# Kernel optimization log

Hardware: AMD Instinct MI355X
Metric: run time of the kernel (lower is better)

Reference implementation:

```python
"""Hybrid diffusion / flow-matching backbone block over latent tokens (2 interleaved layers).

Inputs:
  x      (BATCH, SEQ, D_MODEL)      noisy latent tokens, flattened grid (row = t // GRID_W, col = t % GRID_W)
  c      (BATCH, D_MODEL)           per-sample conditioning vector (timestep + pooled condition)
  ctx    (BATCH, CTX_LEN, D_MODEL)  context tokens (un-noised prefix of the same trunk)
  c_ctx  (D_MODEL,)                 learned conditioning vector used for context tokens
  plus per-layer parameters.
Output:
  (BATCH, SEQ, D_MODEL) latent residual stream after DEPTH layers.

Layer i uses token mixer (i mod 2): 0 = bidirectional S5 diagonal state-space layer + GLU,
1 = multi-scale centred pooling mixer (PoolFormer style). Every layer ends with a gated ConvFFN.
Each sub-layer: sandwich RMSNorm (pre and post) with adaLN shift/scale/gate from SiLU(cond).
"""
import math
import jax, jax.numpy as jnp
from jax import lax

D_MODEL = 2048
BATCH = 2
SEQ = 4096
DEPTH = 2

GRID_W = 64
CTX_LEN = 256
N_MIXERS = 2
MIXER_S5 = 0
S5_GROUP = 16
S5_GROUPS = D_MODEL // S5_GROUP
S5_STATE = 64
S5_DT_MIN = 0.001
S5_DT_MAX = 0.1
POOL_WINDOWS = (2, 4, 8, 16)
POOL_GROUPS = len(POOL_WINDOWS)
POOL_CH = D_MODEL // POOL_GROUPS
D_FF = ((8 * D_MODEL // 3 + 255) // 256) * 256
N_MOD = 6
RMS_EPS = 1e-6
POS_BASE = 10000.0
N_S5_LAYERS = (DEPTH + 1) // 2
N_POOL_LAYERS = DEPTH // 2


def _rmsnorm(x, g):
    xf = x.astype(jnp.float32)
    y = xf * lax.rsqrt(jnp.mean(xf * xf, axis=-1, keepdims=True) + RMS_EPS)
    return (y * g.astype(jnp.float32)).astype(x.dtype)


def _modulate(xn, shift, scale):
    return xn * (1 + scale) + shift


def _grid_pos_emb(n_tokens, dim):
    rows = n_tokens // GRID_W
    r, col = jnp.meshgrid(jnp.arange(rows, dtype=jnp.float32),
                          jnp.arange(GRID_W, dtype=jnp.float32), indexing="ij")
    quarter = dim // 4
    omega = 1.0 / (POS_BASE ** (jnp.arange(quarter, dtype=jnp.float32) / quarter))

    def enc(p):
        ang = p.reshape(-1, 1) * omega[None, :]
        return jnp.concatenate([jnp.sin(ang), jnp.cos(ang)], axis=-1)

    return jnp.concatenate([enc(r), enc(col)], axis=-1)


def _ssm_combine(e1, e2):
    a1r, a1i, b1r, b1i = e1
    a2r, a2i, b2r, b2i = e2
    return (a2r * a1r - a2i * a1i,
            a2r * a1i + a2i * a1r,
            a2r * b1r - a2i * b1i + b2r,
            a2r * b1i + a2i * b1r + b2i)


def _s5_discretize(lam_re, lam_im, log_step, b_re, b_im):
    f32 = jnp.float32
    lam_re, lam_im = lam_re.astype(f32), lam_im.astype(f32)
    b_re, b_im = b_re.astype(f32), b_im.astype(f32)
    dt = jnp.exp(log_step.astype(f32))[:, None]
    mag = jnp.exp(lam_re * dt)
    abar_re = mag * jnp.cos(lam_im * dt)
    abar_im = mag * jnp.sin(lam_im * dt)
    nr, ni = abar_re - 1.0, abar_im
    den = lam_re * lam_re + lam_im * lam_im
    fr = (nr * lam_re + ni * lam_im) / den
    fi = (ni * lam_re - nr * lam_im) / den
    bbar_re = fr[..., None] * b_re - fi[..., None] * b_im
    bbar_im = fr[..., None] * b_im + fi[..., None] * b_re
    return abar_re, abar_im, bbar_re, bbar_im


def _s5_states(u_g, abar_re, abar_im, bbar_re, bbar_im, reverse, h0=None):
    b_re = jnp.einsum("blgc,gpc->blgp", u_g, bbar_re)
    b_im = jnp.einsum("blgc,gpc->blgp", u_g, bbar_im)
    if h0 is not None:
        h0_re, h0_im = h0
        first = -1 if reverse else 0
        b_re = b_re.at[:, first].add(abar_re * h0_re - abar_im * h0_im)
        b_im = b_im.at[:, first].add(abar_re * h0_im + abar_im * h0_re)
    a_re = jnp.broadcast_to(abar_re, b_re.shape)
    a_im = jnp.broadcast_to(abar_im, b_im.shape)
    _, _, h_re, h_im = lax.associative_scan(_ssm_combine, (a_re, a_im, b_re, b_im),
                                            reverse=reverse, axis=1)
    return h_re, h_im


def _s5_readout(h_re, h_im, c_re, c_im):
    return (jnp.einsum("blgp,gcp->blgc", h_re, c_re.astype(jnp.float32))
            - jnp.einsum("blgp,gcp->blgc", h_im, c_im.astype(jnp.float32)))


def _s5_glu(y, glu_w, dtype):
    z = jax.nn.gelu(y).astype(dtype)
    val, gate = jnp.split(z @ glu_w, 2, axis=-1)
    return val * jax.nn.sigmoid(gate)


def _s5_mixer(u, u_c, lam_re, lam_im, log_step, b_re, b_im, c_re, c_im, d_skip, glu_w,
              with_ctx_out):
    bsz, n_lat, dim = u.shape
    n_ctx = u_c.shape[1]
    u_g = u.astype(jnp.float32).reshape(bsz, n_lat, S5_GROUPS, S5_GROUP)
    uc_g = u_c.astype(jnp.float32).reshape(bsz, n_ctx, S5_GROUPS, S5_GROUP)
    dsk = d_skip.astype(jnp.float32).reshape(S5_GROUPS, S5_GROUP)
    y = u_g * dsk
    y_c = uc_g * dsk if with_ctx_out else None
    for direction, rev in ((0, False), (1, True)):
        disc = _s5_discretize(lam_re[direction], lam_im[direction], log_step[direction],
                              b_re[direction], b_im[direction])
        hc_re, hc_im = _s5_states(uc_g, *disc, reverse=rev)
        end = 0 if rev else -1
        h_re, h_im = _s5_states(u_g, *disc, reverse=rev, h0=(hc_re[:, end], hc_im[:, end]))
        y = y + _s5_readout(h_re, h_im, c_re[direction], c_im[direction])
        if with_ctx_out:
            y_c = y_c + _s5_readout(hc_re, hc_im, c_re[direction], c_im[direction])
    out = _s5_glu(y.reshape(bsz, n_lat, dim), glu_w, u.dtype)
    out_c = _s5_glu(y_c.reshape(bsz, n_ctx, dim), glu_w, u.dtype) if with_ctx_out else None
    return out, out_c


def _pool_mixer(u, w, scale):
    bsz, n_tok, dim = u.shape
    uf = u.astype(jnp.float32)
    csum = jnp.concatenate([jnp.zeros((bsz, 1, dim), jnp.float32),
                            jnp.cumsum(uf, axis=1)], axis=1)
    t = jnp.arange(n_tok)
    groups = []
    for g, win in enumerate(POOL_WINDOWS):
        lo = jnp.clip(t - win // 2, 0, n_tok - 1)
        hi = jnp.clip(t + win // 2 - 1, 0, n_tok - 1)
        ch = slice(g * POOL_CH, (g + 1) * POOL_CH)
        cs = csum[:, :, ch]
        cnt = (hi - lo + 1).astype(jnp.float32)[None, :, None]
        groups.append((cs[:, hi + 1] - cs[:, lo]) / cnt - uf[:, :, ch])
    p = jnp.stack(groups, axis=2).astype(u.dtype)
    y = jnp.einsum("blgc,gcd->blgd", p, w).reshape(bsz, n_tok, dim)
    return y * scale


def _conv_ffn(u, up, conv, conv_b, down):
    h = u @ up
    hp = jnp.pad(h, ((0, 0), (1, 1), (0, 0)))
    h = hp[:, :-2] * conv[0] + hp[:, 1:-1] * conv[1] + hp[:, 2:] * conv[2] + conv_b
    val, gate = jnp.split(h, 2, axis=-1)
    return (jax.nn.silu(gate) * val) @ down


def setup_inputs(seed: int = 0) -> dict:
    key = jax.random.key(seed)
    ks = jax.random.split(key, 24)
    f32 = jnp.float32
    nrm = lambda k, shp: jax.random.normal(k, shp, f32)
    G, P, C = S5_GROUPS, S5_STATE, S5_GROUP
    s5_lam_re = -0.5 + 0.01 * nrm(ks[5], (N_S5_LAYERS, 2, G, P))
    s5_lam_im = math.pi * jnp.arange(P, dtype=f32) + 0.01 * nrm(ks[6], (N_S5_LAYERS, 2, G, P))
    s5_log_step = jax.random.uniform(ks[7], (N_S5_LAYERS, 2, G), f32,
                                     math.log(S5_DT_MIN), math.log(S5_DT_MAX))
    ffn_conv = 0.3 * nrm(ks[18], (DEPTH, 3, 2 * D_FF))
    ffn_conv = ffn_conv.at[:, 1].add(1.0)
    return {
        "x": nrm(ks[0], (BATCH, SEQ, D_MODEL)),
        "c": nrm(ks[1], (BATCH, D_MODEL)),
        "ctx": nrm(ks[2], (BATCH, CTX_LEN, D_MODEL)),
        "c_ctx": nrm(ks[3], (D_MODEL,)),
        "ada_w": 0.5 * D_MODEL ** -0.5 * nrm(ks[4], (DEPTH, D_MODEL, N_MOD * D_MODEL)),
        "ada_b": 0.01 * nrm(ks[8], (DEPTH, N_MOD * D_MODEL)),
        "norm_g": 1.0 + 0.05 * nrm(ks[9], (DEPTH, 4, D_MODEL)),
        "s5_lam_re": s5_lam_re,
        "s5_lam_im": s5_lam_im,
        "s5_log_step": s5_log_step,
        "s5_b_re": (2 * C) ** -0.5 * nrm(ks[10], (N_S5_LAYERS, 2, G, P, C)),
        "s5_b_im": (2 * C) ** -0.5 * nrm(ks[11], (N_S5_LAYERS, 2, G, P, C)),
        "s5_c_re": P ** -0.5 * nrm(ks[12], (N_S5_LAYERS, 2, G, C, P)),
        "s5_c_im": P ** -0.5 * nrm(ks[13], (N_S5_LAYERS, 2, G, C, P)),
        "s5_d": nrm(ks[14], (N_S5_LAYERS, D_MODEL)),
        "s5_glu_w": D_MODEL ** -0.5 * nrm(ks[15], (N_S5_LAYERS, D_MODEL, 2 * D_MODEL)),
        "pool_w": POOL_CH ** -0.5 * nrm(ks[16], (N_POOL_LAYERS, POOL_GROUPS, POOL_CH, POOL_CH)),
        "pool_scale": 1.0 + 0.1 * nrm(ks[17], (N_POOL_LAYERS, D_MODEL)),
        "ffn_up": D_MODEL ** -0.5 * nrm(ks[19], (DEPTH, D_MODEL, 2 * D_FF)),
        "ffn_conv": ffn_conv,
        "ffn_conv_b": 0.01 * nrm(ks[20], (DEPTH, 2 * D_FF)),
        "ffn_down": D_FF ** -0.5 * nrm(ks[21], (DEPTH, D_FF, D_MODEL)),
    }


def reference(x, c, ctx, c_ctx, ada_w, ada_b, norm_g, s5_lam_re, s5_lam_im, s5_log_step,
              s5_b_re, s5_b_im, s5_c_re, s5_c_im, s5_d, s5_glu_w, pool_w, pool_scale,
              ffn_up, ffn_conv, ffn_conv_b, ffn_down):
    n_lat = x.shape[1]
    x = x + _grid_pos_emb(n_lat, D_MODEL).astype(x.dtype)[None]
    cond = jax.nn.silu(c)
    cond_ctx = jax.nn.silu(c_ctx)
    h_ctx = ctx
    for i in range(DEPTH):
        kind = i % N_MIXERS
        k = i // N_MIXERS
        ctx_read = kind == MIXER_S5
        ctx_later = any(j % N_MIXERS == MIXER_S5 for j in range(i + 1, DEPTH))
        mod = jnp.split((cond @ ada_w[i] + ada_b[i])[:, None, :], N_MOD, axis=-1)
        u = _modulate(_rmsnorm(x, norm_g[i, 0]), mod[0], mod[1])
        if ctx_read or ctx_later:
            mod_c = jnp.split(cond_ctx @ ada_w[i] + ada_b[i], N_MOD)
            u_c = _modulate(_rmsnorm(h_ctx, norm_g[i, 0]), mod_c[0], mod_c[1])
        if kind == MIXER_S5:
            y, y_c = _s5_mixer(u, u_c, s5_lam_re[k], s5_lam_im[k], s5_log_step[k],
                               s5_b_re[k], s5_b_im[k], s5_c_re[k], s5_c_im[k],
                               s5_d[k], s5_glu_w[k], ctx_later)
        else:
            y = _pool_mixer(u, pool_w[k], pool_scale[k])
            y_c = _pool_mixer(u_c, pool_w[k], pool_scale[k]) if ctx_later else None
        x = x + mod[2] * _rmsnorm(y, norm_g[i, 1])
        f = _conv_ffn(_modulate(_rmsnorm(x, norm_g[i, 2]), mod[3], mod[4]),
                      ffn_up[i], ffn_conv[i], ffn_conv_b[i], ffn_down[i])
        x = x + mod[5] * _rmsnorm(f, norm_g[i, 3])
        if ctx_later:
            h_ctx = h_ctx + mod_c[2] * _rmsnorm(y_c, norm_g[i, 1])
            fc = _conv_ffn(_modulate(_rmsnorm(h_ctx, norm_g[i, 2]), mod_c[3], mod_c[4]),
                           ffn_up[i], ffn_conv[i], ffn_conv_b[i], ffn_down[i])
            h_ctx = h_ctx + mod_c[5] * _rmsnorm(fc, norm_g[i, 3])
    return x
```

## Files before the change

### kernel.hip

```cpp
#include <hip/hip_runtime.h>
#include <cstdio>
#include <cstdint>

#ifndef MK_N_LAUNCHES
#define MK_N_LAUNCHES 1
#endif

namespace pg8 {
#define PG8_LAS __attribute__((address_space(3)))
typedef unsigned short bf16_t;
typedef short bf16x8 __attribute__((ext_vector_type(8)));
typedef float f32x4 __attribute__((ext_vector_type(4)));
typedef float f32x16 __attribute__((ext_vector_type(16)));
typedef unsigned u32x4 __attribute__((ext_vector_type(4)));
typedef unsigned u32x2 __attribute__((ext_vector_type(2)));
constexpr int BM = 256, BK = 64, HALF = 128, HTB = HALF * BK * 2  , STAGE_BYTES = 8 * HTB, NXCD = 8, WGM = 8;

__host__ __device__ __forceinline__ int lds_byte(int r, int c) { const int st = (r >> 4) * 2 + (c >> 5), rr = r & 15, cc = c & 31, ob = rr * 64 + cc * 2; return st * 1024 + (ob ^ (((ob >> 9) & 1) << 5)); }
__host__ __device__ __forceinline__ void stage_rc(int b, int& R, int& C) { const int st = b / 1024, sb = b % 1024, swz = sb ^ (((sb >> 9) & 1) << 5); R = (st >> 1) * 16 + swz / 64; C = (st & 1) * 32 + (swz % 64) / 2; }
__host__ __device__ __forceinline__ int perm32(int rho) { const int n = rho >> 4, i = rho & 15; return 8 * (i >> 2) + 4 * n + (i & 3); }

struct Unit { int pm, pn, g; };
struct Gemm { const bf16_t* A; const bf16_t* Bt; int lda, ldb, K; size_t gsA, gsB; };

struct StaticOrder {
    int nM, nN, nwg, G, c;
    __device__ void init(int M, int N, int G_, int c_) { nM = M / BM; nN = N / BM; nwg = nM * nN; G = G_; c = c_; }
    __device__ bool next(int i, Unit& u) const {
        const long L = (long)i * G + c; if (L >= nwg) return false;
        int wgid = (int)L; { const int q = nwg / NXCD, r = nwg % NXCD, xcd = wgid % NXCD, off = wgid / NXCD; wgid = (xcd < r ? xcd * (q + 1) : r * (q + 1) + (xcd - r) * q) + off; }
        const int nig = WGM * nN, gid = wgid / nig, fm = gid * WGM, gsz = (nM - fm) < WGM ? (nM - fm) : WGM;
        u.pm = fm + ((wgid % nig) % gsz); u.pn = (wgid % nig) / gsz; u.g = 0; return true;
    }
};
struct GroupedOrder {
    int nG, nM, nN, G, c;
    __device__ void init(int nG_, int nM_, int nN_, int G_, int c_) { nG = nG_; nM = nM_; nN = nN_; G = G_; c = c_; }
    __device__ bool next(int i, Unit& u) const {
        const long L = (long)i * G + c; if (L >= (long)nG * nM * nN) return false;
        const int per = nM * nN, r = (int)(L % per); u.g = (int)(L / per); u.pn = r / nM; u.pm = r % nM; return true;
    }
};

__device__ __forceinline__ unsigned cvt_pk_bf16(float lo, float hi) { unsigned r; asm volatile("v_cvt_pk_bf16_f32 %0, %1, %2" : "=v"(r) : "v"(lo), "v"(hi)); return r; }
__device__ __forceinline__ float sigmoidf_fast(float x) { return __builtin_amdgcn_rcpf(1.0f + __builtin_amdgcn_exp2f(-1.44269504089f * x)); }
__device__ __forceinline__ float gelu_tanh(float y) { const float z = 0.7978845608f * (y + 0.044715f * y * y * y); return y * sigmoidf_fast(2.0f * z); }

struct EpiF32G {
    static constexpr bool PERM = false;
    float* C; int ldc; size_t gsC;
    __device__ __forceinline__ void operator()(const f32x4 (&acc)[2][2][4][2], const Unit& u, int wr, int wc, int fr, int fq) const {
        const int row0 = u.pm * BM + wr * 64 + fr, col0 = u.pn * BM + wc * 32 + 4 * fq; float* rowp = C + (size_t)u.g * gsC + (size_t)row0 * ldc + col0;
#pragma unroll
        for (int ai = 0; ai < 2; ++ai) {
#pragma unroll
            for (int m = 0; m < 4; ++m) {
#pragma unroll
                for (int bj = 0; bj < 2; ++bj)
#pragma unroll
                    for (int n = 0; n < 2; ++n) *(f32x4*)(rowp + bj * HALF + n * 16) = acc[ai][bj][m][n];
                asm volatile("" : "+v"(rowp)); rowp += (size_t)16 * ldc; }
            rowp += (size_t)64 * ldc; }
    }
};
struct EpiBf16G {
    static constexpr bool PERM = true;
    bf16_t* O; int ldc; size_t gsO;
    __device__ __forceinline__ void operator()(const f32x4 (&acc)[2][2][4][2], const Unit& u, int wr, int wc, int fr, int fq) const {
        const int row0 = u.pm * BM + wr * 64 + fr, col0 = u.pn * BM + wc * 32 + 8 * fq; bf16_t* rowp = O + (size_t)u.g * gsO + (size_t)row0 * ldc + col0;
#pragma unroll
        for (int ai = 0; ai < 2; ++ai) {
#pragma unroll
            for (int m = 0; m < 4; ++m) {
#pragma unroll
                for (int bj = 0; bj < 2; ++bj) { const f32x4 v0 = acc[ai][bj][m][0], v1 = acc[ai][bj][m][1];
                    u32x4 w; w.x = cvt_pk_bf16(v0[0], v0[1]); w.y = cvt_pk_bf16(v0[2], v0[3]); w.z = cvt_pk_bf16(v1[0], v1[1]); w.w = cvt_pk_bf16(v1[2], v1[3]);
                    *(u32x4*)(rowp + bj * HALF) = w; }
                asm volatile("" : "+v"(rowp)); rowp += (size_t)16 * ldc; }
            rowp += (size_t)64 * ldc; }
    }
};
struct EpiGeluZ {
    static constexpr bool PERM = true;
    bf16_t* Z;
    __device__ __forceinline__ void operator()(const f32x4 (&acc)[2][2][4][2], const Unit& u, int wr, int wc, int fr, int fq) const {
        bf16_t* rowp = Z + ((size_t)(u.pm * 4096 + (wr * 64 + fr) * 16 + 2 * wc + (fq >> 1))) * 2048 + u.g * 16 + 8 * (fq & 1);
#pragma unroll
        for (int ai = 0; ai < 2; ++ai) {
#pragma unroll
            for (int m = 0; m < 4; ++m) {
#pragma unroll
                for (int bj = 0; bj < 2; ++bj) {
// ... 232 lines not shown
        if (old + 1u == (gen + 1u) * nloc) {
            __builtin_amdgcn_fence(__ATOMIC_RELEASE, "agent");
            asm volatile("s_waitcnt vmcnt(0)" ::: "memory");
            const unsigned og = xb_add(&bar[XB_TOP], 1u);
            const unsigned tg = og / nx;
            if (og + 1u == (tg + 1u) * nx) xb_add(&bar[XB_TOPGEN], 1u);
            else XB_SPIN(xb_ld(&bar[XB_TOPGEN]) == tg, bar);
            __builtin_amdgcn_fence(__ATOMIC_ACQUIRE, "agent");
            xb_add(&bar[XB_XGEN(b.x)], 1u);
            asm volatile("s_waitcnt vmcnt(0)" ::: "memory");
        } else {
            XB_SPIN(xb_ld(&bar[XB_XGEN(b.x)]) == gen, bar);
            __builtin_amdgcn_fence(__ATOMIC_ACQUIRE, "agent");
            asm volatile("s_waitcnt vmcnt(0)" ::: "memory");
        }
    }
    __syncthreads();
}

struct Args { const float* in[22]; float* out; unsigned char* ws; int ph_lo, ph_hi, li, pad; };
struct Frame {
    LAS unsigned char* lds;
    int tid, lane, wave, vcu, G;
    float* out; unsigned char* ws;
    __device__ __forceinline__ const float* inp(int i) const { return *(const float* LAS*)(lds + PTR_OFF + 8 * i); }
};
enum { I_X = 0, I_C, I_CTX, I_CCTX, I_ADAW, I_ADAB, I_NORMG, I_LAMRE, I_LAMIM, I_LOGSTEP, I_BRE, I_BIM, I_CRE, I_CIM, I_S5D, I_GLUW, I_POOLW, I_POOLS, I_UP, I_CONV, I_CONVB, I_DOWN };

__device__ __forceinline__ float wave_sum(float v) {
#pragma unroll
    for (int o = 1; o < 64; o <<= 1) v += __shfl_xor(v, o);
    return v;
}

__device__ __forceinline__ void sincos_d(double x, double& s, double& c) {
    const double q = __builtin_rint(x * 0.63661977236758134308);
    double r = __builtin_fma(-q, 1.57079632679489655800e+00, x); r = __builtin_fma(-q, 6.12323399573676603587e-17, r);
    const int iq = ((int)q) & 3; const double r2 = r * r;
    double sp = 1.0 / 6227020800.0; sp = sp * r2 - 1.0 / 39916800.0; sp = sp * r2 + 1.0 / 362880.0; sp = sp * r2 - 1.0 / 5040.0; sp = sp * r2 + 1.0 / 120.0; sp = sp * r2 - 1.0 / 6.0; sp = sp * r2 + 1.0; sp *= r;
    double cp = -1.0 / 87178291200.0; cp = cp * r2 + 1.0 / 479001600.0; cp = cp * r2 - 1.0 / 3628800.0; cp = cp * r2 + 1.0 / 40320.0; cp = cp * r2 - 1.0 / 720.0; cp = cp * r2 + 1.0 / 24.0; cp = cp * r2 - 0.5; cp = cp * r2 + 1.0;
    s = (iq == 0) ? sp : (iq == 1) ? cp : (iq == 2) ? -sp : -cp;
    c = (iq == 0) ? cp : (iq == 1) ? -sp : (iq == 2) ? -cp : sp;
}
__device__ __forceinline__ double exp_d(double x) {
    const double n = __builtin_rint(x * 1.44269504088896340736);
    double r = __builtin_fma(-n, 6.93147180369123816490e-01, x); r = __builtin_fma(-n, 1.90821492927058770002e-10, r);
    double p = 1.0 / 479001600.0;
    p = p * r + 1.0 / 39916800.0; p = p * r + 1.0 / 3628800.0; p = p * r + 1.0 / 362880.0; p = p * r + 1.0 / 40320.0; p = p * r + 1.0 / 5040.0; p = p * r + 1.0 / 720.0;
    p = p * r + 1.0 / 120.0; p = p * r + 1.0 / 24.0; p = p * r + 1.0 / 6.0; p = p * r + 0.5; p = p * r + 1.0; p = p * r + 1.0;
    return __builtin_ldexp(p, (int)n);
}

template <int MODE>
__device__ __forceinline__ void p0_transpose_item(const float* W, int K, int N, bf16* WT, LAS float* scr, int item, int lane) {
    const int nblk = N / 32, kb = item / nblk, nb = item % nblk, k0 = 64 * kb, n0 = 32 * nb;
#pragma unroll 8
    for (int i = 0; i < 32; ++i) { const int kk = 2 * i + (lane >> 5); scr[kk * 33 + (lane & 31)] = W[(size_t)(k0 + kk) * N + n0 + (lane & 31)]; }
    LDS_WAIT(); asm volatile("" ::: "memory");
    const int c = lane & 7;
    int r0 = n0;
    if (MODE == 1) { r0 = (n0 < 2048) ? (256 * (n0 >> 7) + (n0 & 127)) : (256 * ((n0 - 2048) >> 7) + 128 + ((n0 - 2048) & 127)); }
#pragma unroll
    for (int j = 0; j < 4; ++j) { const int n = (lane >> 3) + 8 * j; const LAS float* s = scr + (8 * c) * 33 + n;
        v4u o; o.x = pk2(s[0 * 33], s[1 * 33]); o.y = pk2(s[2 * 33], s[3 * 33]); o.z = pk2(s[4 * 33], s[5 * 33]); o.w = pk2(s[6 * 33], s[7 * 33]);
        *(GAS v4u*)(WT + (size_t)(r0 + n) * K + k0 + 8 * c) = o; }
    LDS_WAIT(); asm volatile("" ::: "memory");
}

__device__ __forceinline__ void p0_ada_item(Frame& F, int it) {
    LAS float* cond = (LAS float*)(F.lds);
    LAS float* red = (LAS float*)(F.lds + 24576);
    const int l = it / 384, r = it % 384, s = r / 48, ct = r % 48, k0 = s * 256 + F.wave * 32, n0 = ct * 256;
    const float* W = F.inp(I_ADAW) + (size_t)l * DM * NMODC + (size_t)k0 * NMODC + n0 + 4 * F.lane;
    f32x4 a0 = {0.f, 0.f, 0.f, 0.f}, a1 = a0, a2 = a0;
#pragma unroll 8
    for (int i = 0; i < 32; ++i) { const f32x4 w = *(const GAS f32x4*)(W + (size_t)i * NMODC);
        const float c0 = cond[k0 + i], c1 = cond[2048 + k0 + i], c2 = cond[4096 + k0 + i];
        a0 += w * c0; a1 += w * c1; a2 += w * c2; }
    *(LAS f32x4*)(red + (F.wave * 3 + 0) * 256 + 4 * F.lane) = a0;
    *(LAS f32x4*)(red + (F.wave * 3 + 1) * 256 + 4 * F.lane) = a1;
    *(LAS f32x4*)(red + (F.wave * 3 + 2) * 256 + 4 * F.lane) = a2;
    __syncthreads();
    float* MODP = (float*)(F.ws + WS_MODP);
    for (int o = F.tid; o < 768; o += NTHR) { const int v = o >> 8, col = o & 255; float sum = 0.f;
#pragma unroll
        for (int w = 0; w < 8; ++w) sum += red[(w * 3 + v) * 256 + col];
        MODP[((size_t)(l * 8 + s) * 3 + v) * NMODC + n0 + col] = sum; }
    __syncthreads();
}

__device__ __forceinline__ void p0_s5_item(Frame& F, int g) {
    LAS float* APR = (LAS float*)(F.lds);
    LAS float* API = APR + 2176;
    LAS float* BBR = API + 2176;
    LAS float* BBI = BBR + 2048;
    LAS float* CCR = BBI + 2048;
    LAS float* CCI = CCR + 2048;
    LAS float* KT = CCI + 2048;
    const float* lam_re = F.inp(I_LAMRE); const float* lam_im = F.inp(I_LAMIM); const float* logst = F.inp(I_LOGSTEP);
    for (int idx = F.tid; idx < 2176; idx += NTHR) { const int p = idx & 63, dk = idx >> 6, d = dk / 17, k = dk % 17;
        const double dt = exp_d((double)logst[d * NG + g]); const double lr = (double)lam_re[(d * NG + g) * 64 + p], li = (double)lam_im[(d * NG + g) * 64 + p];
        const double mag = exp_d((double)k * lr * dt); double sn, cs; sincos_d((double)k * li * dt, sn, cs);
        APR[idx] = (float)(mag * cs); API[idx] = (float)(mag * sn); }
    for (int idx = F.tid; idx < 2048; idx += NTHR) { const int c = idx & 15, dp = idx >> 4, d = dp >> 6, p = dp & 63;
        const double dt = exp_d((double)logst[d * NG + g]); const double lr = (double)lam_re[(d * NG + g) * 64 + p], li = (double)lam_im[(d * NG + g) * 64 + p];
        const double mag = exp_d(lr * dt); double sn, cs; sincos_d(li * dt, sn, cs);
        const double nr = mag * cs - 1.0, ni = mag * sn, den = lr * lr + li * li;
        const double fr = (nr * lr + ni * li) / den, fi = (ni * lr - nr * li) / den;
        const size_t bi = ((size_t)(d * NG + g) * 64 + p) * 16 + c; const double br = (double)F.inp(I_BRE)[bi], bim = (double)F.inp(I_BIM)[bi];
        BBR[idx] = (float)(fr * br - fi * bim); BBI[idx] = (float)(fr * bim + fi * br);
        const int cc = idx >> 6, pp = idx & 63;
        const int d2 = cc >> 4, c2 = cc & 15; const size_t ci = ((size_t)(d2 * NG + g) * 16 + c2) * 64 + pp;
        CCR[idx] = F.inp(I_CRE)[ci]; CCI[idx] = F.inp(I_CIM)[ci]; }
    __syncthreads();
    bf16* WIN = (bf16*)(F.ws + WS_WIN) + (size_t)g * 256 * 256;
    for (int q = F.tid; q < 8192; q += NTHR) { const int n = q >> 5, kc = q & 31, d = n >> 7, part = (n >> 6) & 1, p = n & 63, j = kc >> 1, c0 = 8 * (kc & 1);
        const int e = d == 0 ? 15 - j : j; const float ar = APR[(d * 17 + e) * 64 + p], ai = API[(d * 17 + e) * 64 + p];
        float v[8];
#pragma unroll
        for (int x = 0; x < 8; ++x) { const float br = BBR[(d * 64 + p) * 16 + c0 + x], bi = BBI[(d * 64 + p) * 16 + c0 + x]; v[x] = part == 0 ? ar * br - ai * bi : ar * bi + ai * br; }
        v4u o; o.x = pk2(v[0], v[1]); o.y = pk2(v[2], v[3]); o.z = pk2(v[4], v[5]); o.w = pk2(v[6], v[7]);
        *(GAS v4u*)(WIN + (size_t)n * 256 + 8 * kc) = o; }
    for (int idx = F.tid; idx < 8192; idx += NTHR) { const int c = idx & 15, cp = (idx >> 4) & 15, tau = (idx >> 8) & 15, d = idx >> 12; float s = 0.f;
        for (int p = 0; p < 64; ++p) { const float cr = CCR[(d * 16 + cp) * 64 + p], ci = CCI[(d * 16 + cp) * 64 + p], ar = APR[(d * 17 + tau) * 64 + p], ai = API[(d * 17 + tau) * 64 + p];
            const float mr = cr * ar - ci * ai, mi = cr * ai + ci * ar; s += mr * BBR[(d * 64 + p) * 16 + c] - mi * BBI[(d * 64 + p) * 16 + c]; }
        KT[idx] = s; }
    __syncthreads();
    bf16* W2 = (bf16*)(F.ws + WS_W2) + (size_t)g * 256 * 512;
    const float* dsk = F.inp(I_S5D) + g * 16;
    for (int q = F.tid; q < 16384; q += NTHR) { const int n = q >> 6, kc = q & 63, jp = n >> 4, cp = n & 15; float v[8];
        if (kc < 32) { const int d = kc >> 4, part = (kc >> 3) & 1, p0 = 8 * (kc & 7), e = d == 0 ? jp + 1 : 16 - jp;
#pragma unroll
            for (int x = 0; x < 8; ++x) { const int p = p0 + x; const float cr = CCR[(d * 16 + cp) * 64 + p], ci = CCI[(d * 16 + cp) * 64 + p], ar = APR[(d * 17 + e) * 64 + p], ai = API[(d * 17 + e) * 64 + p];
                v[x] = part == 0 ? cr * ar - ci * ai : -(cr * ai + ci * ar); }
        } else { const int j = (kc - 32) >> 1, c0 = 8 * ((kc - 32) & 1);
#pragma unroll
            for (int x = 0; x < 8; ++x) { const int c = c0 + x; float s = 0.f;
                if (j <= jp) s += KT[((0 * 16 + (jp - j)) * 16 + cp) * 16 + c];
                if (j >= jp) s += KT[((1 * 16 + (j - jp)) * 16 + cp) * 16 + c];
                if (j == jp && c == cp) s += dsk[c];
                v[x] = s; } }
        v4u o; o.x = pk2(v[0], v[1]); o.y = pk2(v[2], v[3]); o.z = pk2(v[4], v[5]); o.w = pk2(v[6], v[7]);
        *(GAS v4u*)(W2 + (size_t)n * 512 + 8 * kc) = o; }
    if (F.tid < 128) { const int d = F.tid >> 6, p = F.tid & 63; float* A16 = (float*)(F.ws + WS_A16) + ((size_t)(d * NG + g) * 64 + p) * 2;
        A16[0] = APR[(d * 17 + 16) * 64 + p]; A16[1] = API[(d * 17 + 16) * 64 + p]; }
    __syncthreads();
}

__device__ __forceinline__ void p0_prologue(Frame& F) {
    for (int g = F.vcu; g < NG; g += F.G) p0_s5_item(F, g);
    { LAS float* cond = (LAS float*)(F.lds);
      for (int i = F.tid; i < 3 * DM; i += NTHR) { const float x = i < 2 * DM ? F.inp(I_C)[i] : F.inp(I_CCTX)[i - 2 * DM]; cond[i] = x * sigm(x); }
      __syncthreads();
      for (int it = F.vcu; it < 768; it += F.G) p0_ada_item(F, it); }
    __syncthreads();
    LAS float* scr = (LAS float*)(F.lds + F.wave * 16384);
    const int gw = F.vcu * NWAVES + F.wave, NGW = F.G * NWAVES;
    constexpr int I_G = (DM / 64) * (2 * DM / 32), I_U = (DM / 64) * (DFF2 / 32), I_D = (DFF / 64) * (DM / 32), I_P = (512 / 64) * (512 / 32);
    constexpr int NITEMS = I_G + 2 * I_U + 2 * I_D + 4 * I_P;
    for (int it = gw; it < NITEMS; it += NGW) {
        int r = it;
        if (r < I_G) { p0_transpose_item<1>(F.inp(I_GLUW), DM, 2 * DM, (bf16*)(F.ws + WS_WGLU), scr, r, F.lane); continue; } r -= I_G;
        if (r < 2 * I_U) { const int l = r / I_U; p0_transpose_item<0>(F.inp(I_UP) + (size_t)l * DM * DFF2, DM, DFF2, (bf16*)(F.ws + WS_WUP) + (size_t)l * DFF2 * DM, scr, r % I_U, F.lane); continue; } r -= 2 * I_U;
        if (r < 2 * I_D) { const int l = r / I_D; p0_transpose_item<0>(F.inp(I_DOWN) + (size_t)l * DFF * DM, DFF, DM, (bf16*)(F.ws + WS_WDN) + (size_t)l * DM * DFF, scr, r % I_D, F.lane); continue; } r -= 2 * I_D;
        { const int gi = r / I_P; p0_transpose_item<0>(F.inp(I_POOLW) + (size_t)gi * 512 * 512, 512, 512, (bf16*)(F.ws + WS_WPOOL) + (size_t)gi * 512 * 512, scr, r % I_P, F.lane); }
    }
}

__device__ __forceinline__ void load_mod(Frame& F, int l, int v, int q, LAS float* dst) {
    const float* MODP = (const float*)(F.ws + WS_MODP); const int col = q * DM + 4 * F.tid;
    f32x4 s = *(const GAS f32x4*)(F.inp(I_ADAB) + l * NMODC + col);
#pragma unroll
    for (int sl = 0; sl < 8; ++sl) s += *(const GAS f32x4*)(MODP + ((size_t)(l * 8 + sl) * 3 + v) * NMODC + col);
    *(LAS f32x4*)(dst + 4 * F.tid) = s;
}

constexpr int STG_PITCH = 4112;
__device__ __forceinline__ void p1_rows(Frame& F) {
    LAS float* shiftL = (LAS float*)(F.lds + 98304);
    LAS float* scaleL = shiftL + 2048;
    LAS unsigned char* stg = F.lds;
    const float* g0 = F.inp(I_NORMG);
    int cur_vec = -1;
    for (int unit = F.vcu; unit < 544; unit += F.G) {
        const bool is_ctx = unit >= 512; const int b = is_ctx ? (unit - 512) >> 4 : unit >> 8, blk = is_ctx ? (unit - 512) & 15 : unit & 255;
        const int vec = is_ctx ? 2 : b;
        if (vec != cur_vec) { __syncthreads(); load_mod(F, 0, vec, 0, shiftL); load_mod(F, 0, vec, 1, scaleL); cur_vec = vec; }
        __syncthreads();
#pragma unroll 1
        for (int rr = 0; rr < 2; ++rr) { const int row = F.wave + 8 * rr, t = blk * 16 + row;
            const float* src = is_ctx ? F.inp(I_CTX) + ((size_t)(b * CTX + t)) * DM : F.inp(I_X) + ((size_t)(b * SEQ + t)) * DM;
            f32x4 v[8]; float ss = 0.f;
#pragma unroll
            for (int j = 0; j < 8; ++j) { v[j] = *(const GAS f32x4*)(src + 4 * F.lane + 256 * j); }
            if (!is_ctx) { const float prow = (float)(t >> 6), pcol = (float)(t & 63);
#pragma unroll
                for (int j = 0; j < 8; ++j) { const float pos = j < 4 ? prow : pcol; const bool is_cos = (j & 2) != 0;
#pragma unroll
                    for (int e = 0; e < 4; ++e) { const int i = (4 * F.lane + 256 * j + e) & 511;
                        const float omega = __builtin_amdgcn_exp2f(-(float)i * (13.287712379549449f / 512.0f));
                        const float rev = pos * omega * 0.15915494309189535f;
                        v[j][e] += is_cos ? __builtin_amdgcn_cosf(rev) : __builtin_amdgcn_sinf(rev); } }
                float* dst = F.out + ((size_t)(b * SEQ + t)) * DM;
#pragma unroll
                for (int j = 0; j < 8; ++j) *(GAS f32x4*)(dst + 4 * F.lane + 256 * j) = v[j]; }
#pragma unroll
            for (int j = 0; j < 8; ++j) ss += (v[j][0] * v[j][0] + v[j][1] * v[j][1]) + (v[j][2] * v[j][2] + v[j][3] * v[j][3]);
            const float rstd = 1.0f / sqrtf(wave_sum(ss) * (1.0f / DM) + RMS_EPS);
#pragma unroll
            for (int j = 0; j < 8; ++j) { const int col = 4 * F.lane + 256 * j; const f32x4 gg = *(const GAS f32x4*)(g0 + col), sc = *(LAS f32x4*)(scaleL + col), sh = *(LAS f32x4*)(shiftL + col);
                const f32x4 u = (v[j] * rstd * gg) * (sc + 1.0f) + sh;
// ... 137 lines not shown
#pragma unroll
        for (int tp = 0; tp < 3; ++tp) { const f32x4 a = *(const GAS f32x4*)(cw + tp * DFF2 + f0), b2 = *(const GAS f32x4*)(cw + tp * DFF2 + f0 + 4), c = *(const GAS f32x4*)(cw + tp * DFF2 + DFF + f0), d = *(const GAS f32x4*)(cw + tp * DFF2 + DFF + f0 + 4);
#pragma unroll
            for (int e = 0; e < 4; ++e) { kv[tp][e] = a[e]; kv[tp][4 + e] = b2[e]; kg[tp][e] = c[e]; kg[tp][4 + e] = d[e]; } }
        { const f32x4 a = *(const GAS f32x4*)(cb + f0), b2 = *(const GAS f32x4*)(cb + f0 + 4), c = *(const GAS f32x4*)(cb + DFF + f0), d = *(const GAS f32x4*)(cb + DFF + f0 + 4);
#pragma unroll
            for (int e = 0; e < 4; ++e) { bv[e] = a[e]; bv[4 + e] = b2[e]; bg[e] = c[e]; bg[4 + e] = d[e]; } }
        float pv[8], pg[8], cv[8], cg[8], nv[8], ng[8];
        const bool has_prev = (t0 & (SEQ - 1)) != 0, has_next = ((t0 + 16) & (SEQ - 1)) != 0;
#define LD8(dstv, dstg, trow) do { const v4u _a = *(const GAS v4u*)(H + (size_t)(trow) * DFF2 + f0), _b = *(const GAS v4u*)(H + (size_t)(trow) * DFF2 + DFF + f0); \
            dstv[0] = bf_lo(_a.x); dstv[1] = bf_hi(_a.x); dstv[2] = bf_lo(_a.y); dstv[3] = bf_hi(_a.y); dstv[4] = bf_lo(_a.z); dstv[5] = bf_hi(_a.z); dstv[6] = bf_lo(_a.w); dstv[7] = bf_hi(_a.w); \
            dstg[0] = bf_lo(_b.x); dstg[1] = bf_hi(_b.x); dstg[2] = bf_lo(_b.y); dstg[3] = bf_hi(_b.y); dstg[4] = bf_lo(_b.z); dstg[5] = bf_hi(_b.z); dstg[6] = bf_lo(_b.w); dstg[7] = bf_hi(_b.w); } while (0)
        if (has_prev) LD8(pv, pg, t0 - 1); else {
#pragma unroll
            for (int e = 0; e < 8; ++e) { pv[e] = 0.f; pg[e] = 0.f; } }
        LD8(cv, cg, t0);
#pragma unroll
        for (int i = 0; i < 16; ++i) {
            if (i < 15 || has_next) LD8(nv, ng, t0 + i + 1); else {
#pragma unroll
                for (int e = 0; e < 8; ++e) { nv[e] = 0.f; ng[e] = 0.f; } }
            float o[8];
#pragma unroll
            for (int e = 0; e < 8; ++e) { const float vv = kv[0][e] * pv[e] + kv[1][e] * cv[e] + kv[2][e] * nv[e] + bv[e], gg = kg[0][e] * pg[e] + kg[1][e] * cg[e] + kg[2][e] * ng[e] + bg[e];
                o[e] = gg * sigm(gg) * vv; }
            v4u w; w.x = pk2(o[0], o[1]); w.y = pk2(o[2], o[3]); w.z = pk2(o[4], o[5]); w.w = pk2(o[6], o[7]);
            *(GAS v4u*)(ACT + (size_t)(t0 + i) * DFF + f0) = w;
#pragma unroll
            for (int e = 0; e < 8; ++e) { pv[e] = cv[e]; pg[e] = cg[e]; cv[e] = nv[e]; cg[e] = ng[e]; }
        }
#undef LD8
    }
}

__global__ void __launch_bounds__(NTHR, 2) fwd_kernel(Args args) {
    extern __shared__ __attribute__((aligned(16))) unsigned char lds[];
    Frame F;
    F.lds = (LAS unsigned char*)lds;
    F.tid = threadIdx.x; F.lane = F.tid & 63; F.wave = __builtin_amdgcn_readfirstlane(F.tid >> 6);
    F.G = gridDim.x; { const int bx = blockIdx.x; F.vcu = (F.G % 8 == 0) ? (bx % 8) * (F.G / 8) + bx / 8 : bx; }
    F.out = args.out; F.ws = args.ws;
    volatile LAS unsigned* MISC = (volatile LAS unsigned*)(F.lds + MISC_OFF);
    for (int u = F.tid; u < (LDS_BYTES - LDSCTL_OFF) / 4; u += NTHR) ((LAS unsigned*)(F.lds + LDSCTL_OFF))[u] = 0u;
    __syncthreads();
    if (F.tid < 22) *(const float* LAS*)(F.lds + PTR_OFF + 8 * F.tid) = args.in[F.tid];
    __syncthreads();
    const bool one_launch = (args.ph_hi - args.ph_lo) > 1;
    XcdBarrier bar; bar.bar = (unsigned*)(F.ws + WS_CTL) + CW_BAR; bar.x = 0; bar.st = nullptr;
    if (one_launch) bar = xcd_barrier_post((unsigned*)(F.ws + WS_CTL) + CW_BAR, MISC + 8);
    const int lo = args.ph_lo, hi = args.ph_hi;
#ifndef PH_MASK
#define PH_MASK 0x1ffff
#endif
#define IN(k) ((((PH_MASK) >> (k)) & 1) && lo <= (k) && (k) < hi)
#define FENCE() do { asm volatile("" : "+v"(F.tid)); F.lane = F.tid & 63; { int _w = F.tid >> 6; asm volatile("" : "+v"(_w)); F.wave = __builtin_amdgcn_readfirstlane(_w); } \
        asm volatile("" : "+s"(F.vcu), "+s"(F.G), "+s"(F.ws), "+s"(F.out), "+s"(F.lds)); ring = F.lds + RING_OFF; } while (0)
#define SEAM(k) do { if (IN(k) && IN((k) + 1)) xcd_barrier(bar); FENCE(); } while (0)
    LAS unsigned char* ring = F.lds + RING_OFF;
    FENCE();

    if (IN(0)) { p0_prologue(F); } SEAM(0);
    if (IN(1)) { p1_rows(F); } SEAM(1);
    if (IN(2)) {
        for (int g = F.vcu; g < NG; g += F.G) p2_ctx_small(F, g);
        VM_WAIT(); __syncthreads();
        pg8::Gemm g{(const pg8::bf16_t*)(F.ws + WS_A2) + 256, (const pg8::bf16_t*)(F.ws + WS_WIN), 512, 256, 256, (size_t)512 * 512, (size_t)256 * 256};
        pg8::GroupedOrder S; S.init(NG, 2, 1, F.G, F.vcu);
        pg8::EpiF32G E{(float*)(F.ws + WS_SLOC), 256, (size_t)512 * 256};
        pg8::gemm_phase<pg8::EpiF32G, pg8::GroupedOrder, true, true>(ring, g, S, E, F.tid);
    } SEAM(2);
    if (IN(3)) { p3_scan(F); } SEAM(3);
    if (IN(4)) {
        pg8::Gemm g{(const pg8::bf16_t*)(F.ws + WS_A2), (const pg8::bf16_t*)(F.ws + WS_W2), 512, 512, 512, (size_t)512 * 512, (size_t)256 * 512};
        pg8::GroupedOrder S; S.init(NG, 2, 1, F.G, F.vcu);
        pg8::EpiGeluZ E{(pg8::bf16_t*)(F.ws + WS_UZ)};
        pg8::gemm_phase<pg8::EpiGeluZ, pg8::GroupedOrder, true, true>(ring, g, S, E, F.tid);
    } SEAM(4);
    if (IN(5)) {
        pg8::Gemm g{(const pg8::bf16_t*)(F.ws + WS_UZ), (const pg8::bf16_t*)(F.ws + WS_WGLU), DM, DM, DM, 0, 0};
        pg8::StaticOrder S; S.init(MT, 2 * DM, F.G, (int)blockIdx.x);
        pg8::EpiGlu E{(pg8::bf16_t*)(F.ws + WS_YF), DM};
        pg8::gemm_phase<pg8::EpiGlu, pg8::StaticOrder, true, true>(ring, g, S, E, F.tid);
    } SEAM(5);
    if (IN(6)) { row_phase<0, true>(F, 0, 2, 1, 0, 3, 4, 2); } SEAM(6);
    for (int l = 0; l < 2; ++l) {
        const int pb = l == 0 ? 7 : 13;
        if (IN(pb)) {
            pg8::Gemm g{(const pg8::bf16_t*)(F.ws + WS_UZ), (const pg8::bf16_t*)(F.ws + WS_WUP) + (size_t)l * DFF2 * DM, DM, DM, DM, 0, 0};
            pg8::StaticOrder S; S.init(MT, DFF2, F.G, (int)blockIdx.x);
            pg8::EpiBf16G E{(pg8::bf16_t*)(F.ws + WS_H), DFF2, 0};
            pg8::gemm_phase<pg8::EpiBf16G, pg8::StaticOrder, true, true>(ring, g, S, E, F.tid);
        } SEAM(pb);
        if (IN(pb + 1)) { conv_phase(F, l); } SEAM(pb + 1);
        if (IN(pb + 2)) {
            pg8::Gemm g{(const pg8::bf16_t*)(F.ws + WS_ACT), (const pg8::bf16_t*)(F.ws + WS_WDN) + (size_t)l * DM * DFF, DFF, DFF, DFF, 0, 0};
            pg8::StaticOrder S; S.init(MT, DM, F.G, (int)blockIdx.x);
            pg8::EpiBf16G E{(pg8::bf16_t*)(F.ws + WS_YF), DM, 0};
            pg8::gemm_phase<pg8::EpiBf16G, pg8::StaticOrder, true, true>(ring, g, S, E, F.tid);
        } SEAM(pb + 2);
        if (l == 0) {
            if (IN(10)) { row_phase<0, true>(F, 0, 5, 3, 1, 0, 1, 4); } SEAM(10);
            if (IN(11)) {
                pg8::Gemm g{(const pg8::bf16_t*)(F.ws + WS_UZ), (const pg8::bf16_t*)(F.ws + WS_WPOOL), DM, 512, 512, (size_t)512, (size_t)512 * 512};
                pg8::GroupedOrder S; S.init(4, MT / 256, 2, F.G, F.vcu);
                pg8::EpiBf16G E{(pg8::bf16_t*)(F.ws + WS_YF), DM, (size_t)512};
                pg8::gemm_phase<pg8::EpiBf16G, pg8::GroupedOrder, true, true>(ring, g, S, E, F.tid);
            } SEAM(11);
            if (IN(12)) { row_phase<1, true>(F, 1, 2, 5, 1, 3, 4, 6); } SEAM(12);
        } else {
            if (IN(16)) { row_phase<0, false>(F, 1, 5, 7, 0, 0, 0, 0); }
        }
    }
#undef IN
#undef SEAM
}

extern "C" void kernel_launch(void* const* d_in, const int* in_sizes, int n_in, void* d_out, int out_size, void* d_ws, size_t ws_size, hipStream_t stream) {
    static int grid = 0;
    if (grid == 0) {
        if (n_in != 22 || out_size != MT * DM || ws_size < WS_END) { fprintf(stderr, "kernel_launch: unexpected problem (n_in %d, out %d, ws %zu); nothing launched\n", n_in, out_size, ws_size); grid = -1; return; }
        int dev = 0, cus = 0, per_cu = 0;
        if (hipGetDevice(&dev) != hipSuccess || hipDeviceGetAttribute(&cus, hipDeviceAttributeMultiprocessorCount, dev) != hipSuccess) { grid = -1; return; }
        if (hipFuncSetAttribute((const void*)fwd_kernel, hipFuncAttributeMaxDynamicSharedMemorySize, LDS_BYTES) != hipSuccess) { fprintf(stderr, "kernel_launch: hipFuncSetAttribute failed\n"); grid = -1; return; }
        if (hipOccupancyMaxActiveBlocksPerMultiprocessor(&per_cu, (const void*)fwd_kernel, NTHR, LDS_BYTES) != hipSuccess || per_cu < 1) { fprintf(stderr, "kernel_launch: occupancy query reports %d blocks per CU\n", per_cu); per_cu = 1; }
        (void)hipGetLastError();
        grid = cus;
    }
    if (grid < 0) return;
    if (hipMemsetAsync((char*)d_ws + WS_CTL, 0, CTL_ZERO_BYTES, stream) != hipSuccess) { fprintf(stderr, "kernel_launch: hipMemsetAsync failed\n"); return; }
    Args a{};
    for (int i = 0; i < 22; ++i) a.in[i] = (const float*)d_in[i];
    a.out = (float*)d_out; a.ws = (unsigned char*)d_ws;
#if MK_N_LAUNCHES == 1
    a.ph_lo = 0; a.ph_hi = NPHASE; a.li = 0;
    hipLaunchKernelGGL(fwd_kernel, dim3(grid), dim3(NTHR), LDS_BYTES, stream, a);
#else
    for (int p = 0; p < NPHASE; ++p) { a.ph_lo = p; a.ph_hi = p + 1; a.li = p; hipLaunchKernelGGL(fwd_kernel, dim3(grid), dim3(NTHR), LDS_BYTES, stream, a); }
#endif
    const hipError_t le = hipPeekAtLastError();
    if (le != hipSuccess) fprintf(stderr, "kernel_launch: launch failed: %s\n", hipGetErrorName(le));
}
```

Baseline: 1.991 ms.

## Widen prologue weight transpose tiles, vectorize kernel-table build, add phase repeat probes

The prologue weight transpose now handles 64x64 tiles per wave: it loads 64 floats per lane into registers, packs them to bf16 pairs in LDS, then writes 16-byte rows, which halves the item count and drops the repacking on the read side. The S5 kernel-table build now gives each thread 16 output columns in f32x4 accumulators with vector LDS reads, replacing a strided scalar loop. It also adds REP_MASK/REPF/REPS macros that can repeat individual phases for timing; these are off by default. The 64-float register array raises register pressure in the prologue.

```diff
diff --git a/kernel.hip b/kernel.hip
--- a/kernel.hip
+++ b/kernel.hip
@@ -24,20 +24,20 @@
 struct Gemm { const bf16_t* A; const bf16_t* Bt; int lda, ldb, K; size_t gsA, gsB; };
 
 struct StaticOrder {
-    int nM, nN, nwg, G, c;
-    __device__ void init(int M, int N, int G_, int c_) { nM = M / BM; nN = N / BM; nwg = nM * nN; G = G_; c = c_; }
+    int nM, nN, nwg, G, c, rep;
+    __device__ void init(int M, int N, int G_, int c_, int rep_ = 1) { nM = M / BM; nN = N / BM; nwg = nM * nN; G = G_; c = c_; rep = rep_; }
     __device__ bool next(int i, Unit& u) const {
-        const long L = (long)i * G + c; if (L >= nwg) return false;
-        int wgid = (int)L; { const int q = nwg / NXCD, r = nwg % NXCD, xcd = wgid % NXCD, off = wgid / NXCD; wgid = (xcd < r ? xcd * (q + 1) : r * (q + 1) + (xcd - r) * q) + off; }
+        const long L = (long)i * G + c; if (L >= (long)nwg * rep) return false;
+        int wgid = (int)(L % nwg); { const int q = nwg / NXCD, r = nwg % NXCD, xcd = wgid % NXCD, off = wgid / NXCD; wgid = (xcd < r ? xcd * (q + 1) : r * (q + 1) + (xcd - r) * q) + off; }
         const int nig = WGM * nN, gid = wgid / nig, fm = gid * WGM, gsz = (nM - fm) < WGM ? (nM - fm) : WGM;
         u.pm = fm + ((wgid % nig) % gsz); u.pn = (wgid % nig) / gsz; u.g = 0; return true;
     }
 };
 struct GroupedOrder {
-    int nG, nM, nN, G, c;
-    __device__ void init(int nG_, int nM_, int nN_, int G_, int c_) { nG = nG_; nM = nM_; nN = nN_; G = G_; c = c_; }
+    int nG, nM, nN, G, c, rep;
+    __device__ void init(int nG_, int nM_, int nN_, int G_, int c_, int rep_ = 1) { nG = nG_; nM = nM_; nN = nN_; G = G_; c = c_; rep = rep_; }
     __device__ bool next(int i, Unit& u) const {
-        const long L = (long)i * G + c; if (L >= (long)nG * nM * nN) return false;
+        long L = (long)i * G + c; if (L >= (long)nG * nM * nN * rep) return false; L %= (long)nG * nM * nN;
         const int per = nM * nN, r = (int)(L % per); u.g = (int)(L / per); u.pn = r / nM; u.pm = r % nM; return true;
     }
 };
@@ -376,17 +376,21 @@
 }
 
 template <int MODE>
-__device__ __forceinline__ void p0_transpose_item(const float* W, int K, int N, bf16* WT, LAS float* scr, int item, int lane) {
-    const int nblk = N / 32, kb = item / nblk, nb = item % nblk, k0 = 64 * kb, n0 = 32 * nb;
-#pragma unroll 8
-    for (int i = 0; i < 32; ++i) { const int kk = 2 * i + (lane >> 5); scr[kk * 33 + (lane & 31)] = W[(size_t)(k0 + kk) * N + n0 + (lane & 31)]; }
+__device__ __forceinline__ void p0_transpose_item(const float* W, int K, int N, bf16* WT, LAS unsigned* scr, int item, int lane) {
+    const int nblk = N / 64, kb = item / nblk, nb = item % nblk, k0 = 64 * kb, n0 = 64 * nb;
+    const float* src = W + (size_t)k0 * N + n0 + lane;
+    float v[64];
+#pragma unroll
+    for (int i = 0; i < 64; ++i) v[i] = *(const GAS float*)(src + (size_t)i * N);
+#pragma unroll
+    for (int i = 0; i < 32; ++i) scr[i * 65 + lane] = pk2(v[2 * i], v[2 * i + 1]);
     LDS_WAIT(); asm volatile("" ::: "memory");
     const int c = lane & 7;
     int r0 = n0;
     if (MODE == 1) { r0 = (n0 < 2048) ? (256 * (n0 >> 7) + (n0 & 127)) : (256 * ((n0 - 2048) >> 7) + 128 + ((n0 - 2048) & 127)); }
 #pragma unroll
-    for (int j = 0; j < 4; ++j) { const int n = (lane >> 3) + 8 * j; const LAS float* s = scr + (8 * c) * 33 + n;
-        v4u o; o.x = pk2(s[0 * 33], s[1 * 33]); o.y = pk2(s[2 * 33], s[3 * 33]); o.z = pk2(s[4 * 33], s[5 * 33]); o.w = pk2(s[6 * 33], s[7 * 33]);
+    for (int j = 0; j < 8; ++j) { const int n = (lane >> 3) + 8 * j; const LAS unsigned* q = scr + (4 * c) * 65 + n;
+        v4u o; o.x = q[0]; o.y = q[65]; o.z = q[130]; o.w = q[195];
         *(GAS v4u*)(WT + (size_t)(r0 + n) * K + k0 + 8 * c) = o; }
     LDS_WAIT(); asm volatile("" ::: "memory");
 }
@@ -445,10 +449,12 @@
         for (int x = 0; x < 8; ++x) { const float br = BBR[(d * 64 + p) * 16 + c0 + x], bi = BBI[(d * 64 + p) * 16 + c0 + x]; v[x] = part == 0 ? ar * br - ai * bi : ar * bi + ai * br; }
         v4u o; o.x = pk2(v[0], v[1]); o.y = pk2(v[2], v[3]); o.z = pk2(v[4], v[5]); o.w = pk2(v[6], v[7]);
         *(GAS v4u*)(WIN + (size_t)n * 256 + 8 * kc) = o; }
-    for (int idx = F.tid; idx < 8192; idx += NTHR) { const int c = idx & 15, cp = (idx >> 4) & 15, tau = (idx >> 8) & 15, d = idx >> 12; float s = 0.f;
-        for (int p = 0; p < 64; ++p) { const float cr = CCR[(d * 16 + cp) * 64 + p], ci = CCI[(d * 16 + cp) * 64 + p], ar = APR[(d * 17 + tau) * 64 + p], ai = API[(d * 17 + tau) * 64 + p];
-            const float mr = cr * ar - ci * ai, mi = cr * ai + ci * ar; s += mr * BBR[(d * 64 + p) * 16 + c] - mi * BBI[(d * 64 + p) * 16 + c]; }
-        KT[idx] = s; }
+    { const int cp = F.tid & 15, tau = (F.tid >> 4) & 15, d = F.tid >> 8; f32x4 s0 = {0.f, 0.f, 0.f, 0.f}, s1 = s0, s2 = s0, s3 = s0;
+#pragma unroll 4
+      for (int p = 0; p < 64; ++p) { const float cr = CCR[(d * 16 + cp) * 64 + p], ci = CCI[(d * 16 + cp) * 64 + p], ar = APR[(d * 17 + tau) * 64 + p], ai = API[(d * 17 + tau) * 64 + p];
+          const float mr = cr * ar - ci * ai, mi = cr * ai + ci * ar; const LAS f32x4* br = (const LAS f32x4*)(BBR + (d * 64 + p) * 16); const LAS f32x4* bi = (const LAS f32x4*)(BBI + (d * 64 + p) * 16);
+          s0 += br[0] * mr - bi[0] * mi; s1 += br[1] * mr - bi[1] * mi; s2 += br[2] * mr - bi[2] * mi; s3 += br[3] * mr - bi[3] * mi; }
+      LAS f32x4* o = (LAS f32x4*)(KT + ((d * 16 + tau) * 16 + cp) * 16); o[0] = s0; o[1] = s1; o[2] = s2; o[3] = s3; }
     __syncthreads();
     bf16* W2 = (bf16*)(F.ws + WS_W2) + (size_t)g * 256 * 512;
     const float* dsk = F.inp(I_S5D) + g * 16;
@@ -478,9 +484,9 @@
       __syncthreads();
       for (int it = F.vcu; it < 768; it += F.G) p0_ada_item(F, it); }
     __syncthreads();
-    LAS float* scr = (LAS float*)(F.lds + F.wave * 16384);
+    LAS unsigned* scr = (LAS unsigned*)(F.lds + F.wave * 16384);
     const int gw = F.vcu * NWAVES + F.wave, NGW = F.G * NWAVES;
-    constexpr int I_G = (DM / 64) * (2 * DM / 32), I_U = (DM / 64) * (DFF2 / 32), I_D = (DFF / 64) * (DM / 32), I_P = (512 / 64) * (512 / 32);
+    constexpr int I_G = (DM / 64) * (2 * DM / 64), I_U = (DM / 64) * (DFF2 / 64), I_D = (DFF / 64) * (DM / 64), I_P = (512 / 64) * (512 / 64);
     constexpr int NITEMS = I_G + 2 * I_U + 2 * I_D + 4 * I_P;
     for (int it = gw; it < NITEMS; it += NGW) {
         int r = it;
@@ -724,33 +730,38 @@
 #ifndef PH_MASK
 #define PH_MASK 0x1ffff
 #endif
+#ifndef REP_MASK
+#define REP_MASK 0
+#endif
 #define IN(k) ((((PH_MASK) >> (k)) & 1) && lo <= (k) && (k) < hi)
+#define REPF(k) (1 + (((REP_MASK) >> (k)) & 1))
+#define REPS(k) for (int _rep = 0; _rep < 1 + (((REP_MASK) >> (k)) & 1); ++_rep, (_rep < 1 + (((REP_MASK) >> (k)) & 1) ? (xcd_barrier(bar), 0) : 0))
 #define FENCE() do { asm volatile("" : "+v"(F.tid)); F.lane = F.tid & 63; { int _w = F.tid >> 6; asm volatile("" : "+v"(_w)); F.wave = __builtin_amdgcn_readfirstlane(_w); } \
         asm volatile("" : "+s"(F.vcu), "+s"(F.G), "+s"(F.ws), "+s"(F.out), "+s"(F.lds)); ring = F.lds + RING_OFF; } while (0)
 #define SEAM(k) do { if (IN(k) && IN((k) + 1)) xcd_barrier(bar); FENCE(); } while (0)
     LAS unsigned char* ring = F.lds + RING_OFF;
     FENCE();
 
-    if (IN(0)) { p0_prologue(F); } SEAM(0);
-    if (IN(1)) { p1_rows(F); } SEAM(1);
+    if (IN(0)) REPS(0) { p0_prologue(F); } SEAM(0);
+    if (IN(1)) REPS(1) { p1_rows(F); } SEAM(1);
     if (IN(2)) {
         for (int g = F.vcu; g < NG; g += F.G) p2_ctx_small(F, g);
         VM_WAIT(); __syncthreads();
         pg8::Gemm g{(const pg8::bf16_t*)(F.ws + WS_A2) + 256, (const pg8::bf16_t*)(F.ws + WS_WIN), 512, 256, 256, (size_t)512 * 512, (size_t)256 * 256};
-        pg8::GroupedOrder S; S.init(NG, 2, 1, F.G, F.vcu);
+        pg8::GroupedOrder S; S.init(NG, 2, 1, F.G, F.vcu, REPF(2));
         pg8::EpiF32G E{(float*)(F.ws + WS_SLOC), 256, (size_t)512 * 256};
         pg8::gemm_phase<pg8::EpiF32G, pg8::GroupedOrder, true, true>(ring, g, S, E, F.tid);
     } SEAM(2);
-    if (IN(3)) { p3_scan(F); } SEAM(3);
+    if (IN(3)) REPS(3) { p3_scan(F); } SEAM(3);
     if (IN(4)) {
         pg8::Gemm g{(const pg8::bf16_t*)(F.ws + WS_A2), (const pg8::bf16_t*)(F.ws + WS_W2), 512, 512, 512, (size_t)512 * 512, (size_t)256 * 512};
-        pg8::GroupedOrder S; S.init(NG, 2, 1, F.G, F.vcu);
+        pg8::GroupedOrder S; S.init(NG, 2, 1, F.G, F.vcu, REPF(4));
         pg8::EpiGeluZ E{(pg8::bf16_t*)(F.ws + WS_UZ)};
         pg8::gemm_phase<pg8::EpiGeluZ, pg8::GroupedOrder, true, true>(ring, g, S, E, F.tid);
     } SEAM(4);
     if (IN(5)) {
         pg8::Gemm g{(const pg8::bf16_t*)(F.ws + WS_UZ), (const pg8::bf16_t*)(F.ws + WS_WGLU), DM, DM, DM, 0, 0};
-        pg8::StaticOrder S; S.init(MT, 2 * DM, F.G, (int)blockIdx.x);
+        pg8::StaticOrder S; S.init(MT, 2 * DM, F.G, (int)blockIdx.x, REPF(5));
         pg8::EpiGlu E{(pg8::bf16_t*)(F.ws + WS_YF), DM};
         pg8::gemm_phase<pg8::EpiGlu, pg8::StaticOrder, true, true>(ring, g, S, E, F.tid);
     } SEAM(5);
@@ -759,14 +770,14 @@
         const int pb = l == 0 ? 7 : 13;
         if (IN(pb)) {
             pg8::Gemm g{(const pg8::bf16_t*)(F.ws + WS_UZ), (const pg8::bf16_t*)(F.ws + WS_WUP) + (size_t)l * DFF2 * DM, DM, DM, DM, 0, 0};
-            pg8::StaticOrder S; S.init(MT, DFF2, F.G, (int)blockIdx.x);
+            pg8::StaticOrder S; S.init(MT, DFF2, F.G, (int)blockIdx.x, REPF(pb));
             pg8::EpiBf16G E{(pg8::bf16_t*)(F.ws + WS_H), DFF2, 0};
             pg8::gemm_phase<pg8::EpiBf16G, pg8::StaticOrder, true, true>(ring, g, S, E, F.tid);
         } SEAM(pb);
-        if (IN(pb + 1)) { conv_phase(F, l); } SEAM(pb + 1);
+        if (IN(pb + 1)) REPS(pb + 1) { conv_phase(F, l); } SEAM(pb + 1);
         if (IN(pb + 2)) {
             pg8::Gemm g{(const pg8::bf16_t*)(F.ws + WS_ACT), (const pg8::bf16_t*)(F.ws + WS_WDN) + (size_t)l * DM * DFF, DFF, DFF, DFF, 0, 0};
-            pg8::StaticOrder S; S.init(MT, DM, F.G, (int)blockIdx.x);
+            pg8::StaticOrder S; S.init(MT, DM, F.G, (int)blockIdx.x, REPF(pb + 2));
             pg8::EpiBf16G E{(pg8::bf16_t*)(F.ws + WS_YF), DM, 0};
             pg8::gemm_phase<pg8::EpiBf16G, pg8::StaticOrder, true, true>(ring, g, S, E, F.tid);
         } SEAM(pb + 2);
@@ -774,7 +785,7 @@
             if (IN(10)) { row_phase<0, true>(F, 0, 5, 3, 1, 0, 1, 4); } SEAM(10);
             if (IN(11)) {
                 pg8::Gemm g{(const pg8::bf16_t*)(F.ws + WS_UZ), (const pg8::bf16_t*)(F.ws + WS_WPOOL), DM, 512, 512, (size_t)512, (size_t)512 * 512};
-                pg8::GroupedOrder S; S.init(4, MT / 256, 2, F.G, F.vcu);
+                pg8::GroupedOrder S; S.init(4, MT / 256, 2, F.G, F.vcu, REPF(11));
                 pg8::EpiBf16G E{(pg8::bf16_t*)(F.ws + WS_YF), DM, (size_t)512};
                 pg8::gemm_phase<pg8::EpiBf16G, pg8::GroupedOrder, true, true>(ring, g, S, E, F.tid);
             } SEAM(11);
```

Result: faster. 1.711 ms (-14.1%).
